# Kernel tuning notes

Hardware: AMD Instinct MI355X
Metric: run time of the kernel (lower is better)

## Reference

```python
"""Hybrid bidirectional encoder trunk (DEPTH layers) with parallel head groups.

Each layer: h = RMSNorm_pre(x); one combined input projection of h is partitioned into
  [pool input u | pool gate zp | q | k | v | attention gate za];
  head group A: multi-scale centred pooling mixer (4 channel groups, windows 2/4/8/16,
    cumulative-sum means minus the token, per-group linear map, per-channel scale), gated by silu(zp);
  head group B: bidirectional differential attention (4 heads, two softmax maps per head,
    rotary positions, learned lambda, per-head RMSNorm, (1 - lambda_init) scaling), gated by silu(za);
  the two group outputs are concatenated and mapped by one output projection;
  x = x + RMSNorm_post(out).
The same parameter arrays process two request groups:
  x_prompt (BATCH, SEQ, D_MODEL) -> y_prompt (BATCH, SEQ, D_MODEL)
  x_sample (DEC_BATCH, DEC_SEQ, D_MODEL) -> y_sample (DEC_BATCH, DEC_SEQ, D_MODEL)
"""
import math
import jax, jax.numpy as jnp
from jax import lax

D_MODEL = 1024
BATCH = 2
SEQ = 16384
DEPTH = 2
DEC_BATCH = 8
DEC_SEQ = 4096

MIX_WIDTH = D_MODEL
POOL_WIDTH = MIX_WIDTH // 2
ATTN_WIDTH = MIX_WIDTH - POOL_WIDTH
POOL_WINDOWS = (2, 4, 8, 16)
N_POOL_GROUPS = len(POOL_WINDOWS)
POOL_GROUP_DIM = POOL_WIDTH // N_POOL_GROUPS
DIFF_HEAD_DIM = 64
N_HEADS = ATTN_WIDTH // (2 * DIFF_HEAD_DIM)
V_HEAD_DIM = 2 * DIFF_HEAD_DIM
ROPE_THETA = 10000.0
Q_BLOCK = 128
NORM_EPS = 1e-6
SUBLN_EPS = 1e-5
IN_WIDTH = 2 * POOL_WIDTH + 4 * ATTN_WIDTH
SPLIT_POINTS = (POOL_WIDTH, 2 * POOL_WIDTH, 2 * POOL_WIDTH + ATTN_WIDTH,
                2 * POOL_WIDTH + 2 * ATTN_WIDTH, 2 * POOL_WIDTH + 3 * ATTN_WIDTH)


def rms_norm(x, g, eps=NORM_EPS):
    xf = x.astype(jnp.float32)
    y = xf * lax.rsqrt(jnp.mean(xf * xf, axis=-1, keepdims=True) + eps)
    return (y * g.astype(jnp.float32)).astype(x.dtype)


def rope(x, S):
    dh = x.shape[-1]
    pos = jnp.arange(S, dtype=jnp.float32)
    inv_freq = ROPE_THETA ** (-jnp.arange(0, dh, 2, dtype=jnp.float32) / dh)
    ang = pos[:, None] * inv_freq[None, :]
    cos = jnp.concatenate([jnp.cos(ang), jnp.cos(ang)], -1)[None, :, None, None, :].astype(x.dtype)
    sin = jnp.concatenate([jnp.sin(ang), jnp.sin(ang)], -1)[None, :, None, None, :].astype(x.dtype)
    x1, x2 = jnp.split(x, 2, axis=-1)
    return x * cos + jnp.concatenate([-x2, x1], axis=-1) * sin


def multiscale_pool(u, pool_w, pool_scale):
    B, S, _ = u.shape
    uf = u.astype(jnp.float32).reshape(B, S, N_POOL_GROUPS, POOL_GROUP_DIM)
    cs = jnp.concatenate([jnp.zeros((B, 1, N_POOL_GROUPS, POOL_GROUP_DIM), jnp.float32),
                          jnp.cumsum(uf, axis=1)], axis=1)
    t = jnp.arange(S)
    means = []
    for g, w in enumerate(POOL_WINDOWS):
        lo = jnp.clip(t - w // 2, 0, S)
        hi = jnp.clip(t - w // 2 + w, 0, S)
        csg = cs[:, :, g]
        s = jnp.take(csg, hi, axis=1) - jnp.take(csg, lo, axis=1)
        means.append(s / (hi - lo).astype(jnp.float32)[None, :, None])
    diff = (jnp.stack(means, axis=2) - uf).astype(u.dtype)
    out = jnp.einsum('bsgc,gcd->bsgd', diff, pool_w).reshape(B, S, POOL_WIDTH)
    return out * pool_scale


def diff_attention(q, k, v, lam, subln_g, lambda_init):
    B, S, H, _, dh = q.shape
    nblk = S // Q_BLOCK
    qb = q.reshape(B, nblk, Q_BLOCK, H, 2, dh).transpose(1, 0, 2, 3, 4, 5)
    scale = dh ** -0.5

    def block(qblk):
        s = jnp.einsum('bqhcd,bkhcd->bhcqk', qblk, k,
                       preferred_element_type=jnp.float32) * scale
        p = jax.nn.softmax(s, axis=-1)
        a = p[:, :, 0] - lam * p[:, :, 1]
        return jnp.einsum('bhqk,bkhe->bqhe', a.astype(v.dtype), v)

    o = lax.map(block, qb)
    o = o.transpose(1, 0, 2, 3, 4).reshape(B, S, H, V_HEAD_DIM)
    o = rms_norm(o, subln_g, SUBLN_EPS) * (1.0 - lambda_init)
    return o.reshape(B, S, ATTN_WIDTH)


def layer(x, l, pre_g, w_in, pool_w, pool_scale, lq1, lk1, lq2, lk2, subln_g, w_out, post_g):
    B, S, _ = x.shape
    h = rms_norm(x, pre_g)
    proj = h @ w_in
    u, zp, q, k, v, za = jnp.split(proj, SPLIT_POINTS, axis=-1)
    pool_out = multiscale_pool(u, pool_w, pool_scale) * jax.nn.silu(zp)
    q = rope(q.reshape(B, S, N_HEADS, 2, DIFF_HEAD_DIM), S)
    k = rope(k.reshape(B, S, N_HEADS, 2, DIFF_HEAD_DIM), S)
    v = v.reshape(B, S, N_HEADS, V_HEAD_DIM)
    lambda_init = 0.8 - 0.6 * math.exp(-0.3 * l)
    lam = (jnp.exp(jnp.sum(lq1.astype(jnp.float32) * lk1.astype(jnp.float32)))
           - jnp.exp(jnp.sum(lq2.astype(jnp.float32) * lk2.astype(jnp.float32)))
           + lambda_init)
    attn_out = diff_attention(q, k, v, lam, subln_g, lambda_init) * jax.nn.silu(za)
    y = jnp.concatenate([pool_out, attn_out], axis=-1) @ w_out
    return x + rms_norm(y, post_g)


def trunk(x, pre_norm_g, w_in, pool_w, pool_scale, lambda_q1, lambda_k1,
          lambda_q2, lambda_k2, subln_g, w_out, post_norm_g):
    for l in range(DEPTH):
        x = layer(x, l, pre_norm_g[l], w_in[l], pool_w[l], pool_scale[l],
                  lambda_q1[l], lambda_k1[l], lambda_q2[l], lambda_k2[l],
                  subln_g[l], w_out[l], post_norm_g[l])
    return x


def setup_inputs(seed: int = 0) -> dict:
    key = jax.random.key(seed)
    ks = jax.random.split(key, 14)
    f32 = jnp.float32
    return {
        "x_prompt": jax.random.normal(ks[0], (BATCH, SEQ, D_MODEL), f32),
        "x_sample": jax.random.normal(ks[1], (DEC_BATCH, DEC_SEQ, D_MODEL), f32),
        "pre_norm_g": 1.0 + 0.02 * jax.random.normal(ks[2], (DEPTH, D_MODEL), f32),
        "w_in": jax.random.normal(ks[3], (DEPTH, D_MODEL, IN_WIDTH), f32) * D_MODEL ** -0.5,
        "pool_w": jax.random.normal(ks[4], (DEPTH, N_POOL_GROUPS, POOL_GROUP_DIM, POOL_GROUP_DIM), f32) * POOL_GROUP_DIM ** -0.5,
        "pool_scale": 1.0 + 0.02 * jax.random.normal(ks[5], (DEPTH, POOL_WIDTH), f32),
        "lambda_q1": 0.1 * jax.random.normal(ks[6], (DEPTH, DIFF_HEAD_DIM), f32),
        "lambda_k1": 0.1 * jax.random.normal(ks[7], (DEPTH, DIFF_HEAD_DIM), f32),
        "lambda_q2": 0.1 * jax.random.normal(ks[8], (DEPTH, DIFF_HEAD_DIM), f32),
        "lambda_k2": 0.1 * jax.random.normal(ks[9], (DEPTH, DIFF_HEAD_DIM), f32),
        "subln_g": 1.0 + 0.02 * jax.random.normal(ks[10], (DEPTH, V_HEAD_DIM), f32),
        "w_out": jax.random.normal(ks[11], (DEPTH, MIX_WIDTH, D_MODEL), f32) * MIX_WIDTH ** -0.5,
        "post_norm_g": 1.0 + 0.02 * jax.random.normal(ks[12], (DEPTH, D_MODEL), f32),
    }


def reference(x_prompt, x_sample, pre_norm_g, w_in, pool_w, pool_scale, lambda_q1, lambda_k1,
              lambda_q2, lambda_k2, subln_g, w_out, post_norm_g):
    y_prompt = trunk(x_prompt, pre_norm_g, w_in, pool_w, pool_scale, lambda_q1, lambda_k1,
                     lambda_q2, lambda_k2, subln_g, w_out, post_norm_g)
    y_sample = trunk(x_sample, pre_norm_g, w_in, pool_w, pool_scale, lambda_q1, lambda_k1,
                     lambda_q2, lambda_k2, subln_g, w_out, post_norm_g)
    return (y_prompt, y_sample)
```

## Files before the change

kernel.hip:

```cpp
#include <hip/hip_runtime.h>
#include <hip/hip_cooperative_groups.h>
#include <cstdio>
#include <cstdint>
namespace cg = cooperative_groups;

#ifndef REP_ATT
#define REP_ATT 0
#endif
#ifndef STAGGER_MAP
#define STAGGER_MAP 1
#endif
#ifndef REP_POST
#define REP_POST 0
#endif
#ifndef REP_GEMM
#define REP_GEMM 0
#endif
#ifndef MK_MULTI
#define MK_MULTI 0
#endif

typedef unsigned short bf16_t;
using bf16x8 = __attribute__((ext_vector_type(8))) short;
using s16x4  = __attribute__((ext_vector_type(4))) short;
// ... 163 lines not shown
#define PG8_WAIT_V(n) asm volatile("s_waitcnt vmcnt(" #n ")" ::: "memory")
#define PG8_WAIT_L(n) asm volatile("s_waitcnt lgkmcnt(" #n ")" ::: "memory")
#define PG8_BAR __builtin_amdgcn_s_barrier()
#define PG8_SCHED __builtin_amdgcn_sched_barrier(0)
  const int nM = T_TOK / BM, nN = N / BM, nwg = nM * nN, G = gridDim.x, cblk = blockIdx.x;
  auto next_unit = [&](int i, int& pm, int& pn) -> bool {
    const long L = (long)i * G + cblk; if (L >= nwg) return false;
    int wgid = (int)L; { const int q = nwg / NXCD, r = nwg % NXCD, xcd = wgid % NXCD, off = wgid / NXCD; wgid = (xcd < r ? xcd * (q + 1) : r * (q + 1) + (xcd - r) * q) + off; }
    const int nig = WGM * nN, gid = wgid / nig, fm = gid * WGM, gsz = (nM - fm) < WGM ? (nM - fm) : WGM;
    pm = fm + ((wgid % nig) % gsz); pn = (wgid % nig) / gsz; return true;
  };
  int cpm, cpn, npm = 0, npn = 0, ui = 0;
  if (!next_unit(0, cpm, cpn)) return;
  f32x4 acc[2][2][4][2];
#pragma unroll
  for (int a = 0; a < 2; ++a)
#pragma unroll
    for (int b = 0; b < 2; ++b)
#pragma unroll
      for (int m = 0; m < 4; ++m)
#pragma unroll
        for (int n = 0; n < 2; ++n) acc[a][b][m][n] = (f32x4){0.f, 0.f, 0.f, 0.f};
  bf16x8 At[4][2], B0[2][2], B1[2][2];
  const char* cA = (const char*)A + (size_t)cpm * tstepA; const char* cB = (const char*)Bt + (size_t)cpn * tstepB;
  PG8_STAGE(PG8_SB(0, 0), cB, voffB); PG8_STAGE(PG8_SB(0, 1), cB + hstepB, voffB); PG8_STAGE(PG8_SA(0, 0), cA, voffA); PG8_STAGE(PG8_SA(0, 1), cA + hstepA, voffA);
  if (wr == 1) PG8_BAR;
  PG8_WAIT_V(2); PG8_BAR;
  PG8_STAGE(PG8_SB(1, 0), cB + kstep, voffB); PG8_STAGE(PG8_SA(1, 0), cA + kstep, voffA); PG8_STAGE(PG8_SB(1, 1), cB + hstepB + kstep, voffB);
  PG8_WAIT_V(6); PG8_BAR;
  for (;;) {
    const bool has_next = next_unit(ui + 1, npm, npn);
    const char* nA = has_next ? (const char*)A + (size_t)npm * tstepA : cA; const char* nB = has_next ? (const char*)Bt + (size_t)npn * tstepB : cB;
    for (int t = 0; t < nt; t += 2) {
      const bool last = (t == nt - 2);
      const char* a1 = cA + (size_t)(t + 1) * kstep;
      const char* a2 = last ? nA : cA + (size_t)(t + 2) * kstep; const char* b2 = last ? nB : cB + (size_t)(t + 2) * kstep;
      const char* a3 = a2 + kstep; const char* b3 = b2 + kstep;
      PG8_LDB(B0, 0, 0); PG8_LDB(B1, 0, 1); PG8_SCHED; PG8_LDA(At, 0, 0); PG8_STAGE(PG8_SA(1, 1), a1 + hstepA, voffA);
      PG8_WAIT_V(8); PG8_WAIT_L(0); PG8_BAR; PG8_MMA(0, 0, At, B0); PG8_MMA(0, 1, At, B1); PG8_BAR; PG8_SCHED;
      PG8_LDA(At, 0, 1); PG8_STAGE(PG8_SB(0, 0), b2, voffB); PG8_STAGE(PG8_SB(0, 1), b2 + hstepB, voffB); PG8_STAGE(PG8_SA(0, 0), a2, voffA);
      PG8_WAIT_V(8); PG8_WAIT_L(0); PG8_BAR; PG8_MMA(1, 0, At, B0); PG8_MMA(1, 1, At, B1); PG8_BAR; PG8_SCHED;
      PG8_LDB(B0, 1, 0); PG8_LDB(B1, 1, 1); PG8_SCHED; PG8_LDA(At, 1, 0); PG8_STAGE(PG8_SA(0, 1), a2 + hstepA, voffA);
      PG8_WAIT_V(8); PG8_WAIT_L(0); PG8_BAR; PG8_MMA(0, 0, At, B0); PG8_MMA(0, 1, At, B1); PG8_BAR; PG8_SCHED;
      PG8_LDA(At, 1, 1); PG8_STAGE(PG8_SB(1, 0), b3, voffB); PG8_STAGE(PG8_SB(1, 1), b3 + hstepB, voffB); PG8_STAGE(PG8_SA(1, 0), a3, voffA);
      PG8_WAIT_V(8); PG8_WAIT_L(0); PG8_BAR; PG8_MMA(1, 0, At, B0); PG8_MMA(1, 1, At, B1); PG8_BAR; PG8_SCHED;
    }
    if (wr == 0) PG8_BAR;
    E(acc, cpm, cpn, wr, wc, fr, fq);
    if (!has_next) break;
#pragma unroll
    for (int a = 0; a < 2; ++a)
#pragma unroll
      for (int b = 0; b < 2; ++b)
#pragma unroll
        for (int m = 0; m < 4; ++m)
#pragma unroll
          for (int n = 0; n < 2; ++n) acc[a][b][m][n] = (f32x4){0.f, 0.f, 0.f, 0.f};
    cpm = npm; cpn = npn; cA = nA; cB = nB; ++ui;
    if (wr == 1) PG8_BAR;
  }
  PG8_WAIT_V(0);
  PG8_BAR;
#undef PG8_SA
#undef PG8_SB
#undef PG8_STAGE
#undef PG8_LDA
#undef PG8_LDB
#undef PG8_MMA
}

struct EpiIn {
  const float* rinv; const float* rope; bf16_t* proj; float* kmax2;
  __device__ __forceinline__ void operator()(const f32x4 (&acc)[2][2][4][2], int pm, int pn, int wr, int wc, int fr, int fq) const {
    const bool isrope = (pn >= 6 && pn <= 9); const float qs = (pn == 6 || pn == 7) ? QSCALE : 1.f;
    const bool isk = (pn == 8 || pn == 9);
    float kmx[2] = {0.f, 0.f};
    float ch[4], cl[4];
    if (isrope) {
#pragma unroll
      for (int jj = 0; jj < 4; ++jj) { const int i = (wc & 1) * 16 + fq * 4 + jj; ch[jj] = rope[2 * i]; cl[jj] = rope[2 * i + 1]; }
    }
    float riv[2][4];
#pragma unroll
    for (int ai = 0; ai < 2; ++ai)
#pragma unroll
      for (int m = 0; m < 4; ++m) riv[ai][m] = rinv[pm * BM + ai * HALF + wr * 64 + m * 16 + fr];
#pragma unroll
    for (int ai = 0; ai < 2; ++ai)
#pragma unroll
      for (int m = 0; m < 4; ++m) {
        const int row = pm * BM + ai * HALF + wr * 64 + m * 16 + fr;
        const float ri = riv[ai][m];
        float cs[4], sn[4];
        if (isrope) {
          const float pos = (float)(row < TP ? (row & (S_P - 1)) : (row & (S_S - 1)));
#pragma unroll
          for (int jj = 0; jj < 4; ++jj) {
            const float h = pos * ch[jj], e = fmaf(pos, ch[jj], -h) + pos * cl[jj];
            const float rev = (h - floorf(h)) + e;
            sn[jj] = __builtin_amdgcn_sinf(rev); cs[jj] = __builtin_amdgcn_cosf(rev);
          }
        }
        bf16_t* rowp = proj + (size_t)row * NPROJ + pn * BM + wc * 32 + 8 * fq;
#pragma unroll
        for (int bj = 0; bj < 2; ++bj) {
          f32x4 v0 = acc[ai][bj][m][0] * ri, v1 = acc[ai][bj][m][1] * ri;
          if (isrope) {
#pragma unroll
            for (int jj = 0; jj < 4; ++jj) { const float a = v0[jj], b = v1[jj]; v0[jj] = (a * cs[jj] - b * sn[jj]) * qs; v1[jj] = (b * cs[jj] + a * sn[jj]) * qs; }
          }
          u32x4 w; w.x = cvtpk(v0[0], v0[1]); w.y = cvtpk(v0[2], v0[3]); w.z = cvtpk(v1[0], v1[1]); w.w = cvtpk(v1[2], v1[3]);
          *(u32x4*)(rowp + bj * HALF) = w;
          if (isk) { float ss = v0[0] * v0[0] + v0[1] * v0[1] + v0[2] * v0[2] + v0[3] * v0[3] + v1[0] * v1[0] + v1[1] * v1[1] + v1[2] * v1[2] + v1[3] * v1[3];
            ss += __shfl_xor(ss, 16); ss += __shfl_xor(ss, 32); kmx[bj] = fmaxf(kmx[bj], ss); }
        }
      }
    if (isk) {
      const int row0 = pm * BM, sq = row0 < TP ? (row0 >> 14) : 2 + ((row0 - TP) >> 12);
#pragma unroll
      for (int bj = 0; bj < 2; ++bj) { float v = kmx[bj];
        v = fmaxf(v, __shfl_xor(v, 1)); v = fmaxf(v, __shfl_xor(v, 2)); v = fmaxf(v, __shfl_xor(v, 4)); v = fmaxf(v, __shfl_xor(v, 8));
        if ((fr | fq) == 0) atomicMax((unsigned*)(kmax2 + (sq * 4 + (pn - 8) * 2 + bj) * 4 + wc), __float_as_uint(v)); }
    }
  }
};
struct EpiOut {
  bf16_t* proj;
  __device__ __forceinline__ void operator()(const f32x4 (&acc)[2][2][4][2], int pm, int pn, int wr, int wc, int fr, int fq) const {
#pragma unroll
    for (int ai = 0; ai < 2; ++ai)
#pragma unroll
      for (int m = 0; m < 4; ++m) {
        const int row = pm * BM + ai * HALF + wr * 64 + m * 16 + fr;
        bf16_t* rowp = proj + (size_t)row * NPROJ + C_U + pn * BM + wc * 32 + 8 * fq;
#pragma unroll
        for (int bj = 0; bj < 2; ++bj) { const f32x4 v0 = acc[ai][bj][m][0], v1 = acc[ai][bj][m][1];
          u32x4 w; w.x = cvtpk(v0[0], v0[1]); w.y = cvtpk(v0[2], v0[3]); w.z = cvtpk(v1[0], v1[1]); w.w = cvtpk(v1[2], v1[3]);
          *(u32x4*)(rowp + bj * HALF) = w; }
      }
  }
};
}

__device__ __forceinline__ void bf8_to_f(const u32x4 w, float* v) {
  v[0] = bflo(w.x); v[1] = bfhi(w.x); v[2] = bflo(w.y); v[3] = bfhi(w.y); v[4] = bflo(w.z); v[5] = bfhi(w.z); v[6] = bflo(w.w); v[7] = bfhi(w.w);
}
__device__ void pool_phase(const Params& p, int l, bool dry = false) {
  const int tid = opaque_tid(), c8 = tid & 63, tq = tid >> 6;
  const int g = c8 >> 4, hw = 1 << g;
  const float* sc = p.pool_scale + l * 512 + c8 * 8;
  float scl[8];
#pragma unroll
  for (int e = 0; e < 8; ++e) scl[e] = sc[e];
  for (int ch = blockIdx.x; ch < T_TOK / 128; ch += gridDim.x) {
    const int t0 = ch * 128 + tq * 16;
    const int S = t0 < TP ? S_P : S_S, pos0 = t0 & (S - 1), s0 = t0 - pos0;
    const bf16_t* ub = p.proj + (size_t)s0 * NPROJ + C_U + c8 * 8;
    float sum[8] = {0, 0, 0, 0, 0, 0, 0, 0};
#pragma unroll
    for (int j = 0; j < 16; ++j) {
      const int r = pos0 - hw + j; const bool ok = (j < 2 * hw) && r >= 0 && r < S; const int rc = min(max(r, 0), S - 1);
      float v[8]; bf8_to_f(*(const u32x4*)(ub + (size_t)rc * NPROJ), v); const float m = ok ? 1.f : 0.f;
#pragma unroll
      for (int e = 0; e < 8; ++e) sum[e] = fmaf(m, v[e], sum[e]);
    }
#pragma unroll
    for (int i4 = 0; i4 < 16; i4 += 4) {
      u32x4 wu[4], wz[4], wa[4], wsb[4];
#pragma unroll
      for (int q = 0; q < 4; ++q) {
        const int pos = pos0 + i4 + q, ra = pos + hw, rs = pos - hw;
        wu[q] = *(const u32x4*)(ub + (size_t)pos * NPROJ);
        wz[q] = *(const u32x4*)(p.proj + (size_t)(t0 + i4 + q) * NPROJ + C_ZP + c8 * 8);
        wa[q] = *(const u32x4*)(ub + (size_t)min(ra, S - 1) * NPROJ); wsb[q] = *(const u32x4*)(ub + (size_t)max(rs, 0) * NPROJ);
      }
#pragma unroll
      for (int q = 0; q < 4; ++q) {
        const int pos = pos0 + i4 + q, t = t0 + i4 + q;
        const int lo = max(pos - hw, 0), hi = min(pos + hw, S);
        const float inv = 1.f / (float)(hi - lo);
        float uc[8], z[8], va[8], vs[8], o[8];
        bf8_to_f(wu[q], uc); bf8_to_f(wz[q], z);
#pragma unroll
        for (int e = 0; e < 8; ++e) o[e] = (sum[e] * inv - uc[e]) * scl[e] * silu(z[e]);
        const u32x4 w = {cvtpk(o[0], o[1]), cvtpk(o[2], o[3]), cvtpk(o[4], o[5]), cvtpk(o[6], o[7])};
        if (!dry) *(u32x4*)(p.proj + (size_t)t * NPROJ + C_ZP + c8 * 8) = w;
        const int ra = pos + hw, rs = pos - hw; const float ma = ra < S ? 1.f : 0.f, ms = rs >= 0 ? 1.f : 0.f;
        bf8_to_f(wa[q], va); bf8_to_f(wsb[q], vs);
#pragma unroll
        for (int e = 0; e < 8; ++e) sum[e] = fmaf(ma, va[e], fmaf(-ms, vs[e], sum[e]));
      }
    }
  }
}

namespace at {
constexpr int KVBLK = 64, LDK = NPROJ;
constexpr size_t SHM_V = KVBLK * 128 * 2, SHM_K = KVBLK * 128 * 2;
constexpr float THRL = 11.5f;
#define KSWZ(row, colB) ((row) * 256 + ((colB) ^ (((row) & 7) << 4)))
__device__ __forceinline__ int crow(int r, int hi) { return (r & 3) + 8 * (r >> 2) + 4 * hi; }
template <bool SH> __device__ __forceinline__ void partialSM(f32x16& p0, f32x16& p1, float& m_reg, float& mn, float& alpha) {
  if constexpr (!SH) {
    alpha = 1.f;
    return;
  }
  float pmax = p0[0];
#pragma unroll
  for (int r = 1; r < 16; ++r) pmax = fmaxf(pmax, p0[r]);
#pragma unroll
  for (int r = 0; r < 16; ++r) pmax = fmaxf(pmax, p1[r]);
  { auto rr = __builtin_amdgcn_permlane32_swap(__float_as_uint(pmax), __float_as_uint(pmax), false, false);
    pmax = fmaxf(__uint_as_float(rr[0]), __uint_as_float(rr[1])); }
  if (__builtin_expect(__all(pmax - m_reg <= THRL), 1)) { mn = m_reg; alpha = 1.f; }
  else { mn = fmaxf(m_reg, pmax); alpha = __builtin_amdgcn_exp2f(m_reg - mn); m_reg = mn; }
#pragma unroll
  for (int r = 0; r < 16; ++r) p0[r] = p0[r] - mn;
#pragma unroll
  for (int r = 0; r < 16; ++r) p1[r] = p1[r] - mn;
#pragma unroll
  for (int r = 0; r < 16; ++r) { p0[r] = __builtin_amdgcn_exp2f(p0[r]); p1[r] = __builtin_amdgcn_exp2f(p1[r]); }
}
template <bool SH> __device__ __forceinline__ void finishSM(f32x16& p0, f32x16& p1, float alpha, float& l_reg, bf16x8& pa0, bf16x8& pa1, bf16x8& pa2, bf16x8& pa3) {
  if constexpr (!SH) {
#pragma unroll
    for (int r = 0; r < 16; ++r) { p0[r] = __builtin_amdgcn_exp2f(p0[r]); p1[r] = __builtin_amdgcn_exp2f(p1[r]); }
  }
  float ps = 0;
#pragma unroll
  for (int r = 0; r < 16; ++r) ps += p0[r];
#pragma unroll
  for (int r = 0; r < 16; ++r) ps += p1[r];
  if constexpr (SH) l_reg = l_reg * alpha + ps; else l_reg += ps;
#define PK4(P, BASE, OUT) do { u32x4 w = {cvtpk_b(P[BASE + 0], P[BASE + 1]), cvtpk_b(P[BASE + 2], P[BASE + 3]), cvtpk_b(P[BASE + 4], P[BASE + 5]), cvtpk_b(P[BASE + 6], P[BASE + 7])}; \
    OUT = *reinterpret_cast<bf16x8*>(&w); } while (0)
  PK4(p0, 0, pa0); PK4(p0, 8, pa1); PK4(p1, 0, pa2); PK4(p1, 8, pa3);
#undef PK4
}
__device__ __forceinline__ void qkt(f32x16& p0, f32x16& p1, const char* Ks, const bf16x8* qr, int r32, int hi, int mapB) {
  p0 = f32x16{}; p1 = f32x16{};
#pragma unroll
  for (int d0 = 0; d0 < 4; ++d0) { const int cb = (d0 * 16 + hi * 8) * 2 + mapB;
    bf16x8 b0 = *reinterpret_cast<const bf16x8*>(Ks + KSWZ(r32, cb));
    bf16x8 b1 = *reinterpret_cast<const bf16x8*>(Ks + KSWZ(32 + r32, cb));
    p0 = __builtin_amdgcn_mfma_f32_32x32x16_bf16(b0, qr[d0], p0, 0, 0, 0);
    p1 = __builtin_amdgcn_mfma_f32_32x32x16_bf16(b1, qr[d0], p1, 0, 0, 0); }
}
__device__ __forceinline__ int v_st(int k, int c) { const int kk = (k & ~0xC) | ((k & 4) << 1) | ((k & 8) >> 1); return ((kk >> 3) * 4 + (c >> 5)) * 512 + ((kk & 7) * 32 + (c & 31)) * 2; }
__device__ __forceinline__ int v_rd_base(int lane) { return ((lane & 3) << 3) | (((lane >> 2) & 3) << 6) | (((lane >> 4) & 1) << 5) | (((lane >> 5) & 1) << 8); }
constexpr int v_rd_off(int d0, int ks, int half) { return d0 * 512 + ks * 4096 + half * 2048; }
template <int OFF> __device__ __forceinline__ s16x4 tr_read(int vb) {
  s16x4 r; asm volatile("ds_read_b64_tr_b16 %0, %1 offset:%2" : "=&v"(r) : "v"(vb), "i"(OFF) : "memory"); return r;
}
template <int D0> __device__ __forceinline__ void pv_one(f32x16& od, int vb, bf16x8 pa0, bf16x8 pa1, bf16x8 pa2, bf16x8 pa3) {
  const s16x4 l0 = tr_read<v_rd_off(D0, 0, 0)>(vb), h0 = tr_read<v_rd_off(D0, 0, 1)>(vb), l1 = tr_read<v_rd_off(D0, 1, 0)>(vb), h1 = tr_read<v_rd_off(D0, 1, 1)>(vb);
  const s16x4 l2 = tr_read<v_rd_off(D0, 2, 0)>(vb), h2 = tr_read<v_rd_off(D0, 2, 1)>(vb), l3 = tr_read<v_rd_off(D0, 3, 0)>(vb), h3 = tr_read<v_rd_off(D0, 3, 1)>(vb);
  asm volatile("s_waitcnt lgkmcnt(0)" ::: "memory"); SBAR();
#define PK(L, H) (bf16x8){L[0], L[1], L[2], L[3], H[0], H[1], H[2], H[3]}
  od = __builtin_amdgcn_mfma_f32_32x32x16_bf16(pa0, PK(l0, h0), od, 0, 0, 0);
  od = __builtin_amdgcn_mfma_f32_32x32x16_bf16(pa1, PK(l1, h1), od, 0, 0, 0);
  od = __builtin_amdgcn_mfma_f32_32x32x16_bf16(pa2, PK(l2, h2), od, 0, 0, 0);
  od = __builtin_amdgcn_mfma_f32_32x32x16_bf16(pa3, PK(l3, h3), od, 0, 0, 0);
#undef PK
}
__device__ __forceinline__ void pv_d0(f32x16* o, int vb, bf16x8 pa0, bf16x8 pa1, bf16x8 pa2, bf16x8 pa3) {
  pv_one<0>(o[0], vb, pa0, pa1, pa2, pa3); pv_one<1>(o[1], vb, pa0, pa1, pa2, pa3); pv_one<2>(o[2], vb, pa0, pa1, pa2, pa3); pv_one<3>(o[3], vb, pa0, pa1, pa2, pa3);
}

struct VFrag { s16x4 l0, h0, l1, h1, l2, h2, l3, h3; };
template <int D0> __device__ __forceinline__ void v_frag_read(VFrag& f, int vb) {
  f.l0 = tr_read<v_rd_off(D0, 0, 0)>(vb); f.h0 = tr_read<v_rd_off(D0, 0, 1)>(vb); f.l1 = tr_read<v_rd_off(D0, 1, 0)>(vb); f.h1 = tr_read<v_rd_off(D0, 1, 1)>(vb);
  f.l2 = tr_read<v_rd_off(D0, 2, 0)>(vb); f.h2 = tr_read<v_rd_off(D0, 2, 1)>(vb); f.l3 = tr_read<v_rd_off(D0, 3, 0)>(vb); f.h3 = tr_read<v_rd_off(D0, 3, 1)>(vb);
}
__device__ __forceinline__ void v_frag_mma(f32x16& od, const VFrag& f, bf16x8 pa0, bf16x8 pa1, bf16x8 pa2, bf16x8 pa3) {
#define PK(L, H) (bf16x8){L[0], L[1], L[2], L[3], H[0], H[1], H[2], H[3]}
  od = __builtin_amdgcn_mfma_f32_32x32x16_bf16(pa0, PK(f.l0, f.h0), od, 0, 0, 0);
  od = __builtin_amdgcn_mfma_f32_32x32x16_bf16(pa1, PK(f.l1, f.h1), od, 0, 0, 0);
  od = __builtin_amdgcn_mfma_f32_32x32x16_bf16(pa2, PK(f.l2, f.h2), od, 0, 0, 0);
  od = __builtin_amdgcn_mfma_f32_32x32x16_bf16(pa3, PK(f.l3, f.h3), od, 0, 0, 0);
#undef PK
}
template <bool PRE> __device__ __forceinline__ void pv_d0_pipe(f32x16* o, int vb, bf16x8 pa0, bf16x8 pa1, bf16x8 pa2, bf16x8 pa3, VFrag& fa) {
  VFrag fb;
  if constexpr (!PRE) v_frag_read<0>(fa, vb);
  asm volatile("s_waitcnt lgkmcnt(0)" ::: "memory"); SBAR();
  v_frag_read<1>(fb, vb); SBAR(); v_frag_mma(o[0], fa, pa0, pa1, pa2, pa3); SBAR(); asm volatile("s_waitcnt lgkmcnt(0)" ::: "memory"); SBAR();
  v_frag_read<2>(fa, vb); SBAR(); v_frag_mma(o[1], fb, pa0, pa1, pa2, pa3); SBAR(); asm volatile("s_waitcnt lgkmcnt(0)" ::: "memory"); SBAR();
  v_frag_read<3>(fb, vb); SBAR(); v_frag_mma(o[2], fa, pa0, pa1, pa2, pa3); SBAR(); asm volatile("s_waitcnt lgkmcnt(0)" ::: "memory"); SBAR();
  v_frag_mma(o[3], fb, pa0, pa1, pa2, pa3);
}

template <bool SH> __device__ __forceinline__ void attn_unit(bf16_t* __restrict__ proj, int tok0, int kv0, int seq, int h, float lam, float oscale, const float* __restrict__ subg, char* lds, bool dry) {
  const int tid = opaque_tid(), wid = __builtin_amdgcn_readfirstlane(tid >> 6), lane = tid & 63, r32 = lane & 31, hi = lane >> 5;
  const int wq = wid & 3, mp = wid >> 2, mapB = mp * 128;
  constexpr int RING = 32768, NRING = 4;
  LAS char* ldsl = (LAS char*)lds;
  float* ws = (float*)(lds + NRING * RING) + wid * 64; float* li_l = ws; float* al_l = ws + 32;
  const bf16_t* Kh = proj + (size_t)kv0 * NPROJ + C_K + h * 128;
  const bf16_t* Vh = proj + (size_t)kv0 * NPROJ + C_V + h * 128;
  float m_reg = -1e30f, l_reg = 0; f32x16 o[4] = {}; bf16x8 qr[4];
  const bf16_t* Qw = proj + (size_t)(tok0 + wq * 32 + r32) * NPROJ + C_Q + h * 128 + mp * 64 + hi * 8;
#pragma unroll
  for (int d0 = 0; d0 < 4; ++d0) qr[d0] = *reinterpret_cast<const bf16x8*>(Qw + d0 * 16);
  int offK[2], offV[2];
#pragma unroll
  for (int i = 0; i < 2; ++i) {
    const int c = i * 512 + tid;
    { const int row = c >> 4, pc = c & 15, scn = pc ^ (row & 7); offK[i] = row * LDK + scn * 8; }
    { const int sub = c >> 5, kk = (sub >> 2) * 8 + ((c >> 2) & 7), col = (sub & 3) * 32 + (c & 3) * 8;
      const int k = kk; offV[i] = k * LDK + col; }
  }
  const int vbb = (int)(uintptr_t)ldsl + 16384 + v_rd_base(lane);
#define GLDS16(src, dst) __builtin_amdgcn_global_load_lds((const unsigned*)(src), (LAS unsigned*)(dst), 16, 0, 0)
#define DMA(t, b) do { const bf16_t* kg_ = Kh + (size_t)(t) * (KVBLK * LDK); const bf16_t* vg_ = Vh + (size_t)(t) * (KVBLK * LDK); LAS char* d_ = ldsl + (b) * RING + wid * 1024; \
    GLDS16(kg_ + offK[0], d_); GLDS16(kg_ + offK[1], d_ + 8192); GLDS16(vg_ + offV[0], d_ + 16384); GLDS16(vg_ + offV[1], d_ + 16384 + 8192); } while (0)
#define KBUF(b) ((const char*)lds + (b) * RING)
#define VBUF(b) (vbb + (b) * RING)
#define LANDED() do { asm volatile("s_waitcnt vmcnt(0)" ::: "memory"); __syncthreads(); } while (0)
#define RESC(a) do { if (SH && __any((a) < 1.f)) { if (hi == 0) al_l[r32] = (a); asm volatile("s_waitcnt lgkmcnt(0)" ::: "memory"); \
    _Pragma("unroll") for (int d = 0; d < 4; ++d) _Pragma("unroll") for (int r = 0; r < 16; ++r) o[d][r] *= al_l[crow(r, hi)]; } } while (0)
  f32x16 pA0, pA1, pB0, pB1; float mnA, mnB, alA, alB; bf16x8 pa0, pa1, pa2, pa3; const int NT = seq / KVBLK;
#define BLK_X(N0, N1, P0, P1, alP, t) do { SBAR(); __builtin_amdgcn_s_setprio(1); qkt(N0, N1, KBUF((t) & 3), qr, r32, hi, mapB); \
    if constexpr (!SH) v_frag_read<0>(vfa, VBUF(((t) - 1) & 3)); \
    finishSM<SH>(P0, P1, alP, l_reg, pa0, pa1, pa2, pa3); __builtin_amdgcn_s_setprio(0); SBAR(); } while (0)
#define BLK_Y(C0, C1, mnC, alC, t) do { if constexpr (SH) pv_d0(o, VBUF((t) & 3), pa0, pa1, pa2, pa3); else pv_d0_pipe<true>(o, VBUF((t) & 3), pa0, pa1, pa2, pa3, vfa); partialSM<SH>(C0, C1, m_reg, mnC, alC); RESC(alC); } while (0)
  const int ty = STAGGER_MAP ? mp : (wid & 1);
  VFrag vfa;
  DMA(0, 0); LANDED();
  DMA(1, 1);
  if (ty == 0) {
    qkt(pA0, pA1, KBUF(0), qr, r32, hi, mapB); partialSM<SH>(pA0, pA1, m_reg, mnA, alA);
    LANDED();
    for (int j = 1; j + 1 < NT; j += 2) {
      BLK_X(pB0, pB1, pA0, pA1, alA, j); DMA(j + 1, (j + 1) & 3); BLK_Y(pB0, pB1, mnB, alB, j - 1); LANDED();
      BLK_X(pA0, pA1, pB0, pB1, alB, j + 1); DMA(j + 2, (j + 2) & 3); BLK_Y(pA0, pA1, mnA, alA, j); LANDED();
    }
    BLK_X(pB0, pB1, pA0, pA1, alA, NT - 1); BLK_Y(pB0, pB1, mnB, alB, NT - 2);
    finishSM<SH>(pB0, pB1, alB, l_reg, pa0, pa1, pa2, pa3); SBAR();
    if constexpr (SH) pv_d0(o, VBUF((NT - 1) & 3), pa0, pa1, pa2, pa3); else pv_d0_pipe<false>(o, VBUF((NT - 1) & 3), pa0, pa1, pa2, pa3, vfa);
  } else {
    qkt(pA0, pA1, KBUF(0), qr, r32, hi, mapB);
    LANDED();
    DMA(2, 2); partialSM<SH>(pA0, pA1, m_reg, mnA, alA); BLK_X(pB0, pB1, pA0, pA1, alA, 1); LANDED();
    for (int j = 2; j + 2 < NT; j += 2) {
      DMA(j + 1, (j + 1) & 3); BLK_Y(pB0, pB1, mnB, alB, j - 2); BLK_X(pA0, pA1, pB0, pB1, alB, j); LANDED();
      DMA(j + 2, (j + 2) & 3); BLK_Y(pA0, pA1, mnA, alA, j - 1); BLK_X(pB0, pB1, pA0, pA1, alA, j + 1); LANDED();
    }
    DMA(NT - 1, (NT - 1) & 3); BLK_Y(pB0, pB1, mnB, alB, NT - 4); BLK_X(pA0, pA1, pB0, pB1, alB, NT - 2); LANDED();
    BLK_Y(pA0, pA1, mnA, alA, NT - 3); BLK_X(pB0, pB1, pA0, pA1, alA, NT - 1);
    BLK_Y(pB0, pB1, mnB, alB, NT - 2);
    finishSM<SH>(pB0, pB1, alB, l_reg, pa0, pa1, pa2, pa3); SBAR();
    if constexpr (SH) pv_d0(o, VBUF((NT - 1) & 3), pa0, pa1, pa2, pa3); else pv_d0_pipe<false>(o, VBUF((NT - 1) & 3), pa0, pa1, pa2, pa3, vfa);
  }
#undef BLK_X
#undef BLK_Y
  u32x4 zg[4];
  bf16_t* zp = proj + (size_t)(tok0 + (tid >> 2)) * NPROJ + C_ZA + h * 128 + (tid & 3) * 32;
#pragma unroll
  for (int i = 0; i < 4; ++i) zg[i] = *(const u32x4*)(zp + i * 8);
  l_reg += __shfl_xor(l_reg, 32);
  if (hi == 0) li_l[r32] = l_reg; asm volatile("s_waitcnt lgkmcnt(0)" ::: "memory");
  float rli[16];
#pragma unroll
  for (int r = 0; r < 16; ++r) rli[r] = __builtin_amdgcn_rcpf(li_l[crow(r, hi)]);
  __syncthreads();
  float* X = (float*)lds;
  if (mp == 1) {
#pragma unroll
    for (int d = 0; d < 4; ++d)
#pragma unroll
      for (int r = 0; r < 16; ++r) X[(wq * 64 + d * 16 + r) * 64 + lane] = o[d][r] * rli[r] * lam;
  }
  __syncthreads();
  if (mp == 0) {
#pragma unroll
    for (int d = 0; d < 4; ++d)
#pragma unroll
      for (int r = 0; r < 16; ++r) { const int ix = (wq * 64 + d * 16 + r) * 64 + lane; X[ix] = o[d][r] * rli[r] - X[ix]; }
  }
  __syncthreads();
  {
    const int row = tid >> 2, dq = tid & 3, rl = row & 31, w = row >> 5, hh = (rl >> 2) & 1, r = (rl & 3) + 4 * (rl >> 3);
    const float* xb = X + (w * 64 + dq * 16 + r) * 64 + hh * 32;
    f32x4 a[8]; float ss = 0.f;
#pragma unroll
    for (int i = 0; i < 8; ++i) { a[i] = *(const f32x4*)(xb + i * 4); ss += a[i][0] * a[i][0] + a[i][1] * a[i][1] + a[i][2] * a[i][2] + a[i][3] * a[i][3]; }
    ss += __shfl_xor(ss, 1); ss += __shfl_xor(ss, 2);
    const float rn = __builtin_amdgcn_rsqf(ss * (1.f / 128.f) + 1e-5f) * oscale;
    const float* gg = subg + dq * 32;
#pragma unroll
    for (int i = 0; i < 4; ++i) {
      const u32x4 z = zg[i];
      const f32x4 a0 = a[2 * i], a1 = a[2 * i + 1]; const f32x4 g0 = *(const f32x4*)(gg + i * 8), g1 = *(const f32x4*)(gg + i * 8 + 4);
      u32x4 wv;
      wv.x = cvtpk(a0[0] * rn * g0[0] * silu(bflo(z.x)), a0[1] * rn * g0[1] * silu(bfhi(z.x)));
      wv.y = cvtpk(a0[2] * rn * g0[2] * silu(bflo(z.y)), a0[3] * rn * g0[3] * silu(bfhi(z.y)));
      wv.z = cvtpk(a1[0] * rn * g1[0] * silu(bflo(z.z)), a1[1] * rn * g1[1] * silu(bfhi(z.z)));
      wv.w = cvtpk(a1[2] * rn * g1[2] * silu(bflo(z.w)), a1[3] * rn * g1[3] * silu(bfhi(z.w)));
      if (!dry) *(u32x4*)(zp + i * 8) = wv;
    }
  }
  __syncthreads();
#undef DMA
#undef GLDS16
#undef KBUF
#undef VBUF
#undef LANDED
#undef RESC
}

__device__ void attn_phase(const Params& p, int l, char* lds, bool dry = false) {
  const float lam = p.lam[l];
  const float oscale = 1.f - (0.8f - 0.6f * expf(-0.3f * (float)l));
  const float* subg = p.subln_g + l * 128;
  for (int u = blockIdx.x; u < 2048; u += gridDim.x) {
    int tok0, kv0, seq, h;
    if (u < 1024) { const int x = u & 7, j = u >> 3; const int b = x >> 2; h = x & 3; seq = S_P; kv0 = b * S_P; tok0 = kv0 + j * 128; }
    else { const int v = u - 1024, x = v & 7, j = v >> 3; const int pr = x * 4 + (j >> 5), b = pr >> 2; h = pr & 3; seq = S_S; kv0 = TP + b * S_S; tok0 = kv0 + (j & 31) * 128; }
    bool need;
    { const int tid = opaque_tid(), wid = tid >> 6, lane = tid & 63, r32 = lane & 31, hi = lane >> 5, wq = wid & 3, mp = wid >> 2;
      const int sq = tok0 < TP ? (tok0 >> 14) : 2 + ((tok0 - TP) >> 12);
      const float* km = p.kmax2 + ((l * 10 + sq) * 4 + h) * 4 + mp * 2;
      const float kmx = sqrtf(km[0] + km[1]) * 1.01f;
      const bf16_t* Qw = p.proj + (size_t)(tok0 + wq * 32 + r32) * NPROJ + C_Q + h * 128 + mp * 64 + hi * 8;
      float ss = 0.f;
#pragma unroll
      for (int d0 = 0; d0 < 4; ++d0) { const u32x4 w = *(const u32x4*)(Qw + d0 * 16);
        ss += bflo(w.x) * bflo(w.x) + bfhi(w.x) * bfhi(w.x) + bflo(w.y) * bflo(w.y) + bfhi(w.y) * bfhi(w.y) + bflo(w.z) * bflo(w.z) + bfhi(w.z) * bfhi(w.z) + bflo(w.w) * bflo(w.w) + bfhi(w.w) * bfhi(w.w); }
      ss += __shfl_xor(ss, 32);
      need = __any(!(sqrtf(ss) * kmx < 100.f)) != 0; }
    if (need) attn_unit<true>(p.proj, tok0, kv0, seq, h, lam, oscale, subg, lds, dry);
    else attn_unit<false>(p.proj, tok0, kv0, seq, h, lam, oscale, subg, lds, dry);
  }
}
}

__device__ void post_phase(const Params& p, int l) {
  const int tid = opaque_tid(), wid = tid >> 6, lane = tid & 63, nw = blockDim.x >> 6;
  const float* pg = p.post_g + l * DM;
  constexpr int R = 2;
  for (int row0 = (blockIdx.x * nw + wid) * R; row0 < T_TOK; row0 += gridDim.x * nw * R) {
    f32x4 y[R][4], x[R][4]; u32x2 xh[R][4], xl[R][4], yb[R][4];
#pragma unroll
    for (int q = 0; q < R; ++q) {
      const int row = row0 + q;
      const bf16_t* yr = p.proj + (size_t)row * NPROJ + C_U;
#pragma unroll
      for (int i = 0; i < 4; ++i) yb[q][i] = __builtin_nontemporal_load((const u32x2*)(yr + i * 256 + lane * 4));
      if (l == 0) {
        const float* xr = row < TP ? p.xp + (size_t)row * DM : p.xs + (size_t)(row - TP) * DM;
#pragma unroll
        for (int i = 0; i < 4; ++i) x[q][i] = __builtin_nontemporal_load((const f32x4*)(xr + i * 256 + lane * 4));
      } else {
        const bf16_t* xo = (const bf16_t*)p.out + (size_t)row * LDX;
#pragma unroll
        for (int i = 0; i < 4; ++i) { xh[q][i] = __builtin_nontemporal_load((const u32x2*)(xo + i * 256 + lane * 4)); xl[q][i] = __builtin_nontemporal_load((const u32x2*)(xo + DM + i * 256 + lane * 4)); }
      }
    }
#pragma unroll
    for (int q = 0; q < R; ++q) {
      const int row = row0 + q;
      bf16_t* xo = (bf16_t*)p.out + (size_t)row * LDX;
      float ss = 0.f;
#pragma unroll
      for (int i = 0; i < 4; ++i) { y[q][i] = (f32x4){bflo(yb[q][i].x), bfhi(yb[q][i].x), bflo(yb[q][i].y), bfhi(yb[q][i].y)};
        ss += y[q][i][0] * y[q][i][0] + y[q][i][1] * y[q][i][1] + y[q][i][2] * y[q][i][2] + y[q][i][3] * y[q][i][3]; }
      if (l != 0) {
#pragma unroll
        for (int i = 0; i < 4; ++i) {
          const u32x2 h = xh[q][i], lo = xl[q][i];
          x[q][i][0] = bflo(h.x) + bflo(lo.x); x[q][i][1] = bfhi(h.x) + bfhi(lo.x); x[q][i][2] = bflo(h.y) + bflo(lo.y); x[q][i][3] = bfhi(h.y) + bfhi(lo.y);
        }
      }
      ss = wave_sum(ss);
      const float ry = __builtin_amdgcn_rsqf(ss * (1.f / DM) + 1e-6f);
      float s2 = 0.f;
#pragma unroll
      for (int i = 0; i < 4; ++i) {
        const f32x4 g = *(const f32x4*)(pg + i * 256 + lane * 4);
#pragma unroll
        for (int e = 0; e < 4; ++e) { x[q][i][e] = x[q][i][e] + y[q][i][e] * ry * g[e]; s2 += x[q][i][e] * x[q][i][e]; }
      }
      if (l == DEPTH - 1) {
        float* orow = p.out + (size_t)row * DM;
#pragma unroll
        for (int i = 0; i < 4; ++i) __builtin_nontemporal_store(x[q][i], (f32x4*)(orow + i * 256 + lane * 4));
      } else {
        s2 = wave_sum(s2);
        if (lane == 0) p.rinv[row] = __builtin_amdgcn_rsqf(s2 * (1.f / DM) + 1e-6f);
#pragma unroll
        for (int i = 0; i < 4; ++i) {
          const unsigned h0 = cvtpk(x[q][i][0], x[q][i][1]), h1 = cvtpk(x[q][i][2], x[q][i][3]);
          const unsigned l0 = cvtpk(x[q][i][0] - bflo(h0), x[q][i][1] - bfhi(h0)), l1 = cvtpk(x[q][i][2] - bflo(h1), x[q][i][3] - bfhi(h1));
          *(u32x2*)(xo + i * 256 + lane * 4) = (u32x2){h0, h1}; *(u32x2*)(xo + DM + i * 256 + lane * 4) = (u32x2){l0, l1};
        }
      }
    }
  }
}

#define XB_TMO      128
#define XB_XCNT(j)  (256  + 64 * (j))
#define XB_XSUB(j)  (1280 + 64 * (j))
#define XB_XGEN(j)  (2304 + 64 * (j))
#define XB_TOP      3328
#define XB_TOPGEN   3392
#define XB_SPIN_CAP (1u << 22)
#define XLAS __attribute__((address_space(3)))
__device__ __forceinline__ unsigned xb_ld(unsigned* p)              { return __hip_atomic_load(p, __ATOMIC_RELAXED, __HIP_MEMORY_SCOPE_AGENT); }
__device__ __forceinline__ unsigned xb_add(unsigned* p, unsigned v) { return __hip_atomic_fetch_add(p, v, __ATOMIC_RELAXED, __HIP_MEMORY_SCOPE_AGENT); }
__device__ __forceinline__ unsigned xb_xcc_id() { return (unsigned)__builtin_amdgcn_s_getreg((3 << 11) | 20) & 0xFu; }
#define XB_SPIN(cond, bar) do { unsigned _sp = 0; while (cond) { __builtin_amdgcn_s_sleep(1); \
    if ((++_sp & 255u) == 0u) { if (xb_ld(&(bar)[XB_TMO])) break; if (_sp > XB_SPIN_CAP) { atomicAdd(&(bar)[XB_TMO], 1u); break; } } } } while (0)
struct XcdBarrier { unsigned* bar; unsigned x; volatile XLAS unsigned* st; };
__device__ __forceinline__ XcdBarrier xcd_barrier_post(unsigned* bar, volatile XLAS unsigned* st) {
  XcdBarrier b; b.bar = bar; b.x = xb_xcc_id(); b.st = st;
  if (threadIdx.x == 0) (void)xb_add(&bar[XB_XCNT(b.x)], 1u);
  return b;
}
__device__ __forceinline__ void xcd_barrier_complete(unsigned* bar, unsigned x, unsigned& nloc, unsigned& nx) {
  const unsigned G = gridDim.x * gridDim.y * gridDim.z;
  unsigned sum, cnt, mine, sp = 0u;
  for (;;) {
    sum = 0u; cnt = 0u; mine = 0u;
#pragma unroll
    for (unsigned j = 0; j < 16; ++j) { const unsigned c = xb_ld(&bar[XB_XCNT(j)]); sum += c; cnt += (c > 0u) ? 1u : 0u; mine = (j == x) ? c : mine; }
    if (sum == G) break;
    __builtin_amdgcn_s_sleep(1);
    if ((++sp & 255u) == 0u) { if (xb_ld(&bar[XB_TMO])) break; if (sp > XB_SPIN_CAP) { atomicAdd(&bar[XB_TMO], 1u); break; } }
  }
  nloc = mine > 0u ? mine : 1u; nx = cnt > 0u ? cnt : 1u;
}
__device__ __forceinline__ void xcd_barrier(const XcdBarrier& b) {
  asm volatile("s_waitcnt vmcnt(0)" ::: "memory");
  __syncthreads();
  if (threadIdx.x == 0) {
    unsigned* bar = b.bar;
    __builtin_amdgcn_s_waitcnt(0);
    unsigned nloc = b.st[0], nx = b.st[1];
    if (nloc == 0u) { xcd_barrier_complete(bar, b.x, nloc, nx); b.st[0] = nloc; b.st[1] = nx; }
    const unsigned old = xb_add(&bar[XB_XSUB(b.x)], 1u);
    const unsigned gen = old / nloc;
    if (old + 1u == (gen + 1u) * nloc) {
      __builtin_amdgcn_fence(__ATOMIC_RELEASE, "agent");
      asm volatile("s_waitcnt vmcnt(0)" ::: "memory");
      const unsigned og = xb_add(&bar[XB_TOP], 1u);
      const unsigned tg = og / nx;
      if (og + 1u == (tg + 1u) * nx) xb_add(&bar[XB_TOPGEN], 1u);
      else XB_SPIN(xb_ld(&bar[XB_TOPGEN]) == tg, bar);
      __builtin_amdgcn_fence(__ATOMIC_ACQUIRE, "agent");
      xb_add(&bar[XB_XGEN(b.x)], 1u);
      asm volatile("s_waitcnt vmcnt(0)" ::: "memory");
    } else {
      XB_SPIN(xb_ld(&bar[XB_XGEN(b.x)]) == gen, bar);
      __builtin_amdgcn_fence(__ATOMIC_ACQUIRE, "agent");
      asm volatile("s_waitcnt vmcnt(0)" ::: "memory");
    }
  }
  __syncthreads();
}

__device__ __forceinline__ void run_phase(const Params& p, int ph, char* shm) {
  if (ph == 0) { phase0(p, shm); return; }
  const int l = (ph - 1) >> 2, s = (ph - 1) & 3;
  if (s == 0) { gm::EpiIn e{p.rinv, p.rope, p.proj, p.kmax2 + l * 160}; gm::gemm_phase(( const bf16_t*)p.out, LDX, p.WinT + (size_t)l * NPROJ * DM, NPROJ, e, shm); }
  else if (s == 1) { pool_phase(p, l); at::attn_phase(p, l, shm); }
  else if (s == 2) { gm::EpiOut e{p.proj}; gm::gemm_phase(p.proj, NPROJ, p.WoutT + (size_t)l * DM * DM, DM, e, shm); }
  else post_phase(p, l);
}

#if MK_MULTI
template <int S> __global__ void __launch_bounds__(NT_THREADS, 1) k_phase(Params p, int l) {
  extern __shared__ __attribute__((aligned(16))) char shm[];
  if (S == 0) phase0(p, shm); else run_phase(p, 1 + 4 * l + (S - 1), shm);
}
#else
__global__ void __launch_bounds__(NT_THREADS, 1) k_mega(Params p) {
  extern __shared__ __attribute__((aligned(16))) char shm[];
  cg::grid_group grid = cg::this_grid();
  volatile XLAS unsigned* xst = (volatile XLAS unsigned*)(XLAS char*)(shm + 131072 + 3072);
  if (threadIdx.x == 0) { xst[0] = 0u; xst[1] = 0u; xst[2] = 0u; xst[3] = 0u; }
  phase0(p, shm);
  grid.sync();
  (void)xcd_barrier_post(p.bar, xst);
#define GSYNC() do { XcdBarrier xb_; xb_.bar = p.bar; xb_.x = xb_xcc_id(); xb_.st = xst; xcd_barrier(xb_); } while (0)
  for (int l = 0; l < DEPTH; ++l) {
#if REP_GEMM
    { gm::EpiIn e{p.rinv, p.rope, p.proj, p.kmax2 + l * 160}; gm::gemm_phase((const bf16_t*)p.out, LDX, p.WinT + (size_t)l * NPROJ * DM, NPROJ, e, shm); }
    GSYNC();
#endif
    { gm::EpiIn e{p.rinv, p.rope, p.proj, p.kmax2 + l * 160}; gm::gemm_phase((const bf16_t*)p.out, LDX, p.WinT + (size_t)l * NPROJ * DM, NPROJ, e, shm); }
    GSYNC();
    pool_phase(p, l);
#if REP_ATT
    at::attn_phase(p, l, shm, true); GSYNC();
#endif
    at::attn_phase(p, l, shm);
    GSYNC();
#if REP_GEMM
    { gm::EpiOut e{p.proj}; gm::gemm_phase(p.proj, NPROJ, p.WoutT + (size_t)l * DM * DM, DM, e, shm); }
    GSYNC();
#endif
    { gm::EpiOut e{p.proj}; gm::gemm_phase(p.proj, NPROJ, p.WoutT + (size_t)l * DM * DM, DM, e, shm); }
    GSYNC();
#if REP_POST
    if (l == 0) { post_phase(p, l); GSYNC(); }
#endif
    post_phase(p, l);
    if (l + 1 < DEPTH) GSYNC();
  }
}
#endif

extern "C" void kernel_launch(void* const* d_in, const int* in_sizes, int n_in, void* d_out, int out_size, void* d_ws, size_t ws_size, hipStream_t stream) {
  Params p{};
  p.xp = (const float*)d_in[0]; p.xs = (const float*)d_in[1]; p.pre_g = (const float*)d_in[2]; p.w_in = (const float*)d_in[3];
  p.pool_w = (const float*)d_in[4]; p.pool_scale = (const float*)d_in[5]; p.lq1 = (const float*)d_in[6]; p.lk1 = (const float*)d_in[7];
  p.lq2 = (const float*)d_in[8]; p.lk2 = (const float*)d_in[9]; p.subln_g = (const float*)d_in[10]; p.w_out = (const float*)d_in[11]; p.post_g = (const float*)d_in[12];
  p.out = (float*)d_out;
  char* w = (char*)d_ws; size_t off = 0;
  p.proj = (bf16_t*)(w + off); off += (size_t)T_TOK * NPROJ * 2;
  p.WinT = (bf16_t*)(w + off); off += (size_t)DEPTH * NPROJ * DM * 2;
  p.WoutT = (bf16_t*)(w + off); off += (size_t)DEPTH * DM * DM * 2;
  p.rinv = (float*)(w + off); off += (size_t)T_TOK * 4;
  p.rope = (float*)(w + off); off += 256;
  p.lam = (float*)(w + off); off += 256;
  p.kmax2 = (float*)(w + off); off += 2048;
  p.bar = (unsigned*)(w + off); off += 16384;
  if (off > ws_size) { fprintf(stderr, "kernel_launch: workspace too small (%zu > %zu)\n", off, ws_size); return; }
#if MK_MULTI
  static int ok = 0;
  if (!ok) {
    (void)hipFuncSetAttribute((const void*)k_phase<0>, hipFuncAttributeMaxDynamicSharedMemorySize, (int)SHM_BYTES);
    (void)hipFuncSetAttribute((const void*)k_phase<1>, hipFuncAttributeMaxDynamicSharedMemorySize, (int)SHM_BYTES);
    (void)hipFuncSetAttribute((const void*)k_phase<2>, hipFuncAttributeMaxDynamicSharedMemorySize, (int)SHM_BYTES);
    (void)hipFuncSetAttribute((const void*)k_phase<3>, hipFuncAttributeMaxDynamicSharedMemorySize, (int)SHM_BYTES);
    (void)hipFuncSetAttribute((const void*)k_phase<4>, hipFuncAttributeMaxDynamicSharedMemorySize, (int)SHM_BYTES);
    ok = 1; }
  hipLaunchKernelGGL(k_phase<0>, dim3(256), dim3(NT_THREADS), SHM_BYTES, stream, p, 0);
  for (int l = 0; l < DEPTH; ++l) {
    hipLaunchKernelGGL(k_phase<1>, dim3(256), dim3(NT_THREADS), SHM_BYTES, stream, p, l);
    hipLaunchKernelGGL(k_phase<2>, dim3(256), dim3(NT_THREADS), SHM_BYTES, stream, p, l);
    hipLaunchKernelGGL(k_phase<3>, dim3(256), dim3(NT_THREADS), SHM_BYTES, stream, p, l);
    hipLaunchKernelGGL(k_phase<4>, dim3(256), dim3(NT_THREADS), SHM_BYTES, stream, p, l);
  }
#else
  static int grid_blocks = 0;
  if (!grid_blocks) {
    (void)hipFuncSetAttribute((const void*)k_mega, hipFuncAttributeMaxDynamicSharedMemorySize, (int)SHM_BYTES);
    int dev = 0, cus = 0, per_cu = 0;
    (void)hipGetDevice(&dev);
    (void)hipDeviceGetAttribute(&cus, hipDeviceAttributeMultiprocessorCount, dev);
    (void)hipOccupancyMaxActiveBlocksPerMultiprocessor(&per_cu, k_mega, NT_THREADS, SHM_BYTES);
    if (per_cu > 1) per_cu = 1;
    grid_blocks = cus * per_cu;
  }
  void* args[] = {&p};
  hipError_t e = hipLaunchCooperativeKernel((void*)k_mega, dim3(grid_blocks), dim3(NT_THREADS), args, SHM_BYTES, stream);
// ... 4 lines not shown
```

Before: 5.643 ms.

## Rebalance attention KV DMA issue between wave groups and interleave with PV MMAs

Replaces the per-wave K/V global-to-LDS copies with inline-asm global_load_lds sequences that set m0 explicitly. The copy work is split unevenly: waves on the first stagger path now load only V, while waves on the second path load K on behalf of the other group and interleave their loads between the PV fragment MMAs. The aim is to take DMA issue off the critical path of the softmax-heavy wave group and overlap it with matrix work. This adds inline asm that saves and restores m0, and cross-wave address arithmetic that depends on the exact stagger mapping.

```diff
diff --git a/kernel.hip b/kernel.hip
--- a/kernel.hip
+++ b/kernel.hip
@@ -489,18 +489,28 @@
   const bf16_t* Qw = proj + (size_t)(tok0 + wq * 32 + r32) * NPROJ + C_Q + h * 128 + mp * 64 + hi * 8;
 #pragma unroll
   for (int d0 = 0; d0 < 4; ++d0) qr[d0] = *reinterpret_cast<const bf16x8*>(Qw + d0 * 16);
-  int offK[2], offV[2];
-#pragma unroll
-  for (int i = 0; i < 2; ++i) {
-    const int c = i * 512 + tid;
-    { const int row = c >> 4, pc = c & 15, scn = pc ^ (row & 7); offK[i] = row * LDK + scn * 8; }
-    { const int sub = c >> 5, kk = (sub >> 2) * 8 + ((c >> 2) & 7), col = (sub & 3) * 32 + (c & 3) * 8;
-      const int k = kk; offV[i] = k * LDK + col; }
-  }
+  unsigned vk0, vv0;
+  { const int c = tid;
+    { const int row = c >> 4, pc = c & 15, scn = pc ^ (row & 7); vk0 = (unsigned)(row * LDK + scn * 8) * 2u; }
+    { const int sub = c >> 5, kk = (sub >> 2) * 8 + ((c >> 2) & 7), col = (sub & 3) * 32 + (c & 3) * 8; vv0 = (unsigned)(kk * LDK + col) * 2u; } }
+  const unsigned ldsb = (unsigned)(uintptr_t)ldsl;
   const int vbb = (int)(uintptr_t)ldsl + 16384 + v_rd_base(lane);
 #define GLDS16(src, dst) __builtin_amdgcn_global_load_lds((const unsigned*)(src), (LAS unsigned*)(dst), 16, 0, 0)
-#define DMA(t, b) do { const bf16_t* kg_ = Kh + (size_t)(t) * (KVBLK * LDK); const bf16_t* vg_ = Vh + (size_t)(t) * (KVBLK * LDK); LAS char* d_ = ldsl + (b) * RING + wid * 1024; \
-    GLDS16(kg_ + offK[0], d_); GLDS16(kg_ + offK[1], d_ + 8192); GLDS16(vg_ + offV[0], d_ + 16384); GLDS16(vg_ + offV[1], d_ + 16384 + 8192); } while (0)
+#define DMA(t, b) do { const char* kg_ = (const char*)(Kh + (size_t)(t) * (KVBLK * LDK)); const char* vg_ = (const char*)(Vh + (size_t)(t) * (KVBLK * LDK)); \
+    const char* kg1_ = kg_ + 32 * LDK * 2; const char* vg1_ = vg_ + 32 * LDK * 2; const unsigned d_ = ldsb + (b) * RING + wid * 1024; unsigned keep_; \
+    asm volatile("s_mov_b32 %0, m0\n\t" \
+                 "s_mov_b32 m0, %1\n\ts_nop 0\n\tglobal_load_lds_dwordx4 %5, %7\n\t" \
+                 "s_mov_b32 m0, %2\n\ts_nop 0\n\tglobal_load_lds_dwordx4 %5, %8\n\t" \
+                 "s_mov_b32 m0, %3\n\ts_nop 0\n\tglobal_load_lds_dwordx4 %6, %9\n\t" \
+                 "s_mov_b32 m0, %4\n\ts_nop 0\n\tglobal_load_lds_dwordx4 %6, %10\n\t" \
+                 "s_mov_b32 m0, %0" \
+                 : "=&s"(keep_) : "s"(d_), "s"(d_ + 8192u), "s"(d_ + 16384u), "s"(d_ + 16384u + 8192u), "v"(vk0), "v"(vv0), "s"(kg_), "s"(kg1_), "s"(vg_), "s"(vg1_) : "memory"); } while (0)
+#define DMA1X(t, b, q, ws) do { const char* g_ = (const char*)(((q) < 2 ? Kh : Vh) + (size_t)(t) * (KVBLK * LDK)) + (((q) & 1) ? 32 * LDK * 2 : 0) + ((ws) - wid) * (4 * LDK * 2); \
+    const unsigned d_ = ldsb + (b) * RING + (ws) * 1024 + (q) * 8192u; unsigned keep_; \
+    asm volatile("s_mov_b32 %0, m0\n\ts_mov_b32 m0, %1\n\ts_nop 0\n\tglobal_load_lds_dwordx4 %2, %3\n\ts_mov_b32 m0, %0" \
+                 : "=&s"(keep_) : "s"(d_), "v"((q) < 2 ? vk0 : vv0), "s"(g_) : "memory"); } while (0)
+#define DMA1(t, b, q) DMA1X(t, b, q, wid)
+#define DMAV(t, b) do { DMA1(t, b, 2); DMA1(t, b, 3); } while (0)
 #define KBUF(b) ((const char*)lds + (b) * RING)
 #define VBUF(b) (vbb + (b) * RING)
 #define LANDED() do { asm volatile("s_waitcnt vmcnt(0)" ::: "memory"); __syncthreads(); } while (0)
@@ -511,6 +521,14 @@
     if constexpr (!SH) v_frag_read<0>(vfa, VBUF(((t) - 1) & 3)); \
     finishSM<SH>(P0, P1, alP, l_reg, pa0, pa1, pa2, pa3); __builtin_amdgcn_s_setprio(0); SBAR(); } while (0)
 #define BLK_Y(C0, C1, mnC, alC, t) do { if constexpr (SH) pv_d0(o, VBUF((t) & 3), pa0, pa1, pa2, pa3); else pv_d0_pipe<true>(o, VBUF((t) & 3), pa0, pa1, pa2, pa3, vfa); partialSM<SH>(C0, C1, m_reg, mnC, alC); RESC(alC); } while (0)
+#define BLK_Y1(C0, C1, mnC, alC, t, td) do { if constexpr (SH) { DMA(td, (td) & 3); DMA1X(td, (td) & 3, 0, wid - 4); DMA1X(td, (td) & 3, 1, wid - 4); pv_d0(o, VBUF((t) & 3), pa0, pa1, pa2, pa3); } else { \
+      const int vb_ = VBUF((t) & 3); VFrag fb_; \
+      asm volatile("s_waitcnt lgkmcnt(0)" ::: "memory"); SBAR(); \
+      v_frag_read<1>(fb_, vb_); SBAR(); v_frag_mma(o[0], vfa, pa0, pa1, pa2, pa3); DMA1(td, (td) & 3, 0); DMA1X(td, (td) & 3, 0, wid - 4); SBAR(); asm volatile("s_waitcnt lgkmcnt(0)" ::: "memory"); SBAR(); \
+      v_frag_read<2>(vfa, vb_); SBAR(); v_frag_mma(o[1], fb_, pa0, pa1, pa2, pa3); DMA1(td, (td) & 3, 1); DMA1X(td, (td) & 3, 1, wid - 4); SBAR(); asm volatile("s_waitcnt lgkmcnt(0)" ::: "memory"); SBAR(); \
+      v_frag_read<3>(fb_, vb_); SBAR(); v_frag_mma(o[2], vfa, pa0, pa1, pa2, pa3); DMA1(td, (td) & 3, 2); SBAR(); asm volatile("s_waitcnt lgkmcnt(0)" ::: "memory"); SBAR(); \
+      v_frag_mma(o[3], fb_, pa0, pa1, pa2, pa3); DMA1(td, (td) & 3, 3); SBAR(); } \
+    partialSM<SH>(C0, C1, m_reg, mnC, alC); RESC(alC); } while (0)
   const int ty = STAGGER_MAP ? mp : (wid & 1);
   VFrag vfa;
   DMA(0, 0); LANDED();
@@ -519,8 +537,8 @@
     qkt(pA0, pA1, KBUF(0), qr, r32, hi, mapB); partialSM<SH>(pA0, pA1, m_reg, mnA, alA);
     LANDED();
     for (int j = 1; j + 1 < NT; j += 2) {
-      BLK_X(pB0, pB1, pA0, pA1, alA, j); DMA(j + 1, (j + 1) & 3); BLK_Y(pB0, pB1, mnB, alB, j - 1); LANDED();
-      BLK_X(pA0, pA1, pB0, pB1, alB, j + 1); DMA(j + 2, (j + 2) & 3); BLK_Y(pA0, pA1, mnA, alA, j); LANDED();
+      BLK_X(pB0, pB1, pA0, pA1, alA, j); DMAV(j + 1, (j + 1) & 3); BLK_Y(pB0, pB1, mnB, alB, j - 1); LANDED();
+      BLK_X(pA0, pA1, pB0, pB1, alB, j + 1); DMAV(j + 2, (j + 2) & 3); BLK_Y(pA0, pA1, mnA, alA, j); LANDED();
     }
     BLK_X(pB0, pB1, pA0, pA1, alA, NT - 1); BLK_Y(pB0, pB1, mnB, alB, NT - 2);
     finishSM<SH>(pB0, pB1, alB, l_reg, pa0, pa1, pa2, pa3); SBAR();
@@ -528,12 +546,12 @@
   } else {
     qkt(pA0, pA1, KBUF(0), qr, r32, hi, mapB);
     LANDED();
-    DMA(2, 2); partialSM<SH>(pA0, pA1, m_reg, mnA, alA); BLK_X(pB0, pB1, pA0, pA1, alA, 1); LANDED();
+    DMA(2, 2); DMA1X(2, 2, 0, wid - 4); DMA1X(2, 2, 1, wid - 4); partialSM<SH>(pA0, pA1, m_reg, mnA, alA); BLK_X(pB0, pB1, pA0, pA1, alA, 1); LANDED();
     for (int j = 2; j + 2 < NT; j += 2) {
-      DMA(j + 1, (j + 1) & 3); BLK_Y(pB0, pB1, mnB, alB, j - 2); BLK_X(pA0, pA1, pB0, pB1, alB, j); LANDED();
-      DMA(j + 2, (j + 2) & 3); BLK_Y(pA0, pA1, mnA, alA, j - 1); BLK_X(pB0, pB1, pA0, pA1, alA, j + 1); LANDED();
-    }
-    DMA(NT - 1, (NT - 1) & 3); BLK_Y(pB0, pB1, mnB, alB, NT - 4); BLK_X(pA0, pA1, pB0, pB1, alB, NT - 2); LANDED();
+      BLK_Y1(pB0, pB1, mnB, alB, j - 2, j + 1); BLK_X(pA0, pA1, pB0, pB1, alB, j); LANDED();
+      BLK_Y1(pA0, pA1, mnA, alA, j - 1, j + 2); BLK_X(pB0, pB1, pA0, pA1, alA, j + 1); LANDED();
+    }
+    BLK_Y1(pB0, pB1, mnB, alB, NT - 4, NT - 1); BLK_X(pA0, pA1, pB0, pB1, alB, NT - 2); LANDED();
     BLK_Y(pA0, pA1, mnA, alA, NT - 3); BLK_X(pB0, pB1, pA0, pA1, alA, NT - 1);
     BLK_Y(pB0, pB1, mnB, alB, NT - 2);
     finishSM<SH>(pB0, pB1, alB, l_reg, pa0, pa1, pa2, pa3); SBAR();
@@ -541,6 +559,10 @@
   }
 #undef BLK_X
 #undef BLK_Y
+#undef BLK_Y1
+#undef DMA1
+#undef DMA1X
+#undef DMAV
   u32x4 zg[4];
   bf16_t* zp = proj + (size_t)(tok0 + (tid >> 2)) * NPROJ + C_ZA + h * 128 + (tid & 3) * 32;
 #pragma unroll
```

Measured after the change: 5.550 ms. No clear change (-1.7%).
